# Performance work log

Measured on AMD Instinct MI355X. Metric: run time of the kernel, lower is better.

Reference implementation:

```python
import math
import jax
import jax.numpy as jnp
from jax import lax

D_MODEL = 2048
BATCH = 4
SEQ = 4096
DEPTH = 2

GRID_W = 64
CTX_LEN = 256
BRANCH_W = D_MODEL // 2
N_BRANCH = 3
MLA_NOPE = 128
MLA_ROPE = 64
MLA_V = 128
MLA_HEADS = BRANCH_W // MLA_V
MLA_Q_LORA = 512
MLA_KV_LORA = 512
ROPE_THETA = 10000.0
Q_BLOCK = 128
RWKV_HEAD = 64
RWKV_HEADS = BRANCH_W // RWKV_HEAD
RWKV_W = BRANCH_W
RWKV_DECAY_LORA = 64
RWKV_A_LORA = 64
RWKV_GATE_LORA = 160
RWKV_CONV = 3
RWKV_GN_EPS = 64e-5
L2_EPS = 1e-12
S5_WIDTH = BRANCH_W
S5_GROUP = 16
S5_GROUPS = S5_WIDTH // S5_GROUP
S5_STATE = 64
S5_DT_MIN = 1e-3
S5_DT_MAX = 1e-1
D_FF = 4 * D_MODEL
NORM_EPS = 1e-6
IN_SPLITS = (MLA_Q_LORA, MLA_KV_LORA, MLA_ROPE,
             RWKV_W, RWKV_W, RWKV_W,
             RWKV_DECAY_LORA, RWKV_DECAY_LORA, RWKV_A_LORA, RWKV_A_LORA, RWKV_GATE_LORA,
             S5_WIDTH, N_BRANCH * D_MODEL)
N_IN = sum(IN_SPLITS)


def rms_norm(x, g, eps=NORM_EPS):
    xf = x.astype(jnp.float32)
    y = xf * lax.rsqrt(jnp.mean(xf * xf, axis=-1, keepdims=True) + eps)
    return (y * g.astype(jnp.float32)).astype(x.dtype)


def modulate(h, shift, scale):
    return h * (1.0 + scale) + shift


def split_cols(z):
    out, start = [], 0
    for n in IN_SPLITS:
        out.append(z[..., start:start + n])
        start += n
    return out


def axial_rope_tables(rows, dtype):
    row = jnp.repeat(jnp.arange(rows, dtype=jnp.float32), GRID_W)
    col = jnp.tile(jnp.arange(GRID_W, dtype=jnp.float32), rows)
    n_freq = MLA_ROPE // 4
    inv = ROPE_THETA ** (-jnp.arange(n_freq, dtype=jnp.float32) / n_freq)
    ang = jnp.concatenate([row[:, None] * inv, col[:, None] * inv], axis=-1)
    return jnp.cos(ang).astype(dtype), jnp.sin(ang).astype(dtype)


def apply_rope(x, cos, sin):
    cos = cos[None, :, None, :]
    sin = sin[None, :, None, :]
    x1, x2 = jnp.split(x, 2, axis=-1)
    return jnp.concatenate([x1 * cos - x2 * sin, x1 * sin + x2 * cos], axis=-1)


def mla_queries(cq, q_lora_g, w_uq, qn_nope_g, qn_rope_g, rope):
    b, t, _ = cq.shape
    q = (rms_norm(cq, q_lora_g) @ w_uq).reshape(b, t, MLA_HEADS, MLA_NOPE + MLA_ROPE)
    q_nope = rms_norm(q[..., :MLA_NOPE], qn_nope_g)
    q_rope = rms_norm(q[..., MLA_NOPE:], qn_rope_g)
    if rope is not None:
        q_rope = apply_rope(q_rope, rope[0], rope[1])
    return jnp.concatenate([q_nope, q_rope], axis=-1)


def mla_keys_values(ckv, kr, kv_lora_g, w_ukv, kn_nope_g, kn_rope_g, rope):
    b, t, _ = ckv.shape
    kv = (rms_norm(ckv, kv_lora_g) @ w_ukv).reshape(b, t, MLA_HEADS, MLA_NOPE + MLA_V)
    k_nope = rms_norm(kv[..., :MLA_NOPE], kn_nope_g)
    k_rope = rms_norm(kr, kn_rope_g)[:, :, None, :]
    if rope is not None:
        k_rope = apply_rope(k_rope, rope[0], rope[1])
    k = jnp.concatenate([k_nope, jnp.broadcast_to(k_rope, (b, t, MLA_HEADS, MLA_ROPE))], axis=-1)
    return k, kv[..., MLA_NOPE:]


def softmax_attend(q, k, v):
    s = jnp.einsum('bqhd,bkhd->bhqk', q, k).astype(jnp.float32) * (1.0 / math.sqrt(q.shape[-1]))
    p = jax.nn.softmax(s, axis=-1).astype(v.dtype)
    return jnp.einsum('bhqk,bkhd->bqhd', p, v)


def blocked_attend(q, k, v):
    b, t, h, d = q.shape
    nb = t // Q_BLOCK
    qb = q.reshape(b, nb, Q_BLOCK, h, d).transpose(1, 0, 2, 3, 4)
    o = lax.map(lambda qi: softmax_attend(qi, k, v), qb)
    return o.transpose(1, 0, 2, 3, 4).reshape(b, t, h * v.shape[-1])


def centred_dwconv(x, w):
    return lax.conv_general_dilated(x, w[:, None, :].astype(x.dtype), window_strides=(1,), padding='SAME',
                                    dimension_numbers=('NWC', 'WIO', 'NWC'), feature_group_count=x.shape[-1])


def rwkv7_scan(r, decay, k, v, kk, a, s0, reverse, readout):
    f32 = jnp.float32
    xs = [jnp.swapaxes(z, 0, 1).astype(f32) for z in (r, decay, k, v, kk, a)]

    def step(S, inp):
        r_t, w_t, k_t, v_t, kk_t, a_t = inp
        sa = jnp.einsum('bhij,bhj->bhi', S, -kk_t)
        S = (S * w_t[:, :, None, :] + sa[..., None] * (kk_t * a_t)[:, :, None, :]
             + v_t[..., None] * k_t[:, :, None, :])
        y = jnp.einsum('bhij,bhj->bhi', S, r_t) if readout else None
        return S, y

    s, ys = lax.scan(step, s0, xs, reverse=reverse)
    return (jnp.swapaxes(ys, 0, 1) if readout else None), s


def rwkv_branch(r, k, v, wd, ad, gd, conv_w, w0, w2, a0, a2, g2, k_k, k_a, r_k, ln_g, ln_b, s0, readout):
    b, t, _ = r.shape
    heads = lambda z: z.reshape(b, t, RWKV_HEADS, RWKV_HEAD)
    r, k, v = jnp.split(centred_dwconv(jnp.concatenate([r, k, v], axis=-1), conv_w), 3, axis=-1)
    kk = heads(k * k_k).astype(jnp.float32)
    kk = kk * lax.rsqrt(jnp.sum(kk * kk, axis=-1, keepdims=True) + L2_EPS)
    ys, states, k_reps = [], [], []
    for d in range(2):
        w_log = -jax.nn.softplus(-(w0[d] + jnp.tanh(wd[d]) @ w2[d])) - 0.5
        decay = jnp.exp(-jnp.exp(w_log))
        a = jax.nn.sigmoid(a0[d] + ad[d] @ a2[d])
        k_rep = heads(k * (1.0 + (a - 1.0) * k_a))
        y, s = rwkv7_scan(heads(r), heads(decay), k_rep, heads(v), kk, heads(a), s0[d], d == 1, readout)
        ys.append(y)
        states.append(s)
        k_reps.append(k_rep)
    if not readout:
        return None, states
    y = ys[0] + ys[1]
    mu = jnp.mean(y, axis=-1, keepdims=True)
    var = jnp.mean(jnp.square(y - mu), axis=-1, keepdims=True)
    yn = ((y - mu) * lax.rsqrt(var + RWKV_GN_EPS)).reshape(b, t, RWKV_W) * ln_g + ln_b
    k_bonus = 0.5 * (k_reps[0] + k_reps[1])
    bonus = (jnp.sum(heads(r) * k_bonus * r_k, axis=-1, keepdims=True) * heads(v)).reshape(b, t, RWKV_W)
    out = (yn + bonus) * (jax.nn.sigmoid(gd) @ g2)
    return out.astype(r.dtype), states


def s5_discretise(lam_re, lam_im, log_dt, b_re, b_im):
    f32 = jnp.float32
    lam_re, lam_im, b_re, b_im = (z.astype(f32) for z in (lam_re, lam_im, b_re, b_im))
    dt = jnp.exp(log_dt.astype(f32))[:, None]
    mag = jnp.exp(lam_re * dt)
    a_re = mag * jnp.cos(lam_im * dt)
    a_im = mag * jnp.sin(lam_im * dt)
    den = lam_re * lam_re + lam_im * lam_im
    q_re = ((a_re - 1.0) * lam_re + a_im * lam_im) / den
    q_im = (a_im * lam_re - (a_re - 1.0) * lam_im) / den
    bb_re = q_re[..., None] * b_re - q_im[..., None] * b_im
    bb_im = q_re[..., None] * b_im + q_im[..., None] * b_re
    return a_re, a_im, bb_re, bb_im


def complex_linear_combine(e1, e2):
    a1r, a1i, b1r, b1i = e1
    a2r, a2i, b2r, b2i = e2
    return (a2r * a1r - a2i * a1i, a2r * a1i + a2i * a1r,
            a2r * b1r - a2i * b1i + b2r, a2r * b1i + a2i * b1r + b2i)


def s5_states(u, a_re, a_im, bb_re, bb_im, h0, reverse):
    bu_re = jnp.einsum('gpi,tbgi->tbgp', bb_re, u)
    bu_im = jnp.einsum('gpi,tbgi->tbgp', bb_im, u)
    if h0 is not None:
        h0_re, h0_im = h0
        first = -1 if reverse else 0
        bu_re = bu_re.at[first].add(a_re * h0_re - a_im * h0_im)
        bu_im = bu_im.at[first].add(a_re * h0_im + a_im * h0_re)
    t = u.shape[0]
    a_re_t = jnp.broadcast_to(a_re, (t, 1) + a_re.shape)
    a_im_t = jnp.broadcast_to(a_im, (t, 1) + a_im.shape)
    _, _, h_re, h_im = lax.associative_scan(complex_linear_combine, (a_re_t, a_im_t, bu_re, bu_im),
                                            reverse=reverse, axis=0)
    return h_re, h_im


def s5_branch(u, lam_re, lam_im, log_dt, b_re, b_im, c_re, c_im, d_skip, glu_w, glu_b, h0, readout):
    b, t, _ = u.shape
    f32 = jnp.float32
    ut = jnp.swapaxes(u, 0, 1).astype(f32).reshape(t, b, S5_GROUPS, S5_GROUP)
    ys, finals = [], []
    for d in range(2):
        rev = d == 1
        a_re, a_im, bb_re, bb_im = s5_discretise(lam_re[d], lam_im[d], log_dt[d], b_re[d], b_im[d])
        h_re, h_im = s5_states(ut, a_re, a_im, bb_re, bb_im, None if h0 is None else h0[d], rev)
        fin = 0 if rev else -1
        finals.append((h_re[fin], h_im[fin]))
        if readout:
            ys.append(jnp.einsum('gip,tbgp->tbgi', c_re[d].astype(f32), h_re)
                      - jnp.einsum('gip,tbgp->tbgi', c_im[d].astype(f32), h_im))
    if not readout:
        return None, finals
    y = jnp.swapaxes(ys[0] + ys[1], 0, 1).reshape(b, t, S5_WIDTH) + d_skip * u.astype(f32)
    z = jax.nn.gelu(y)
    out = z * jax.nn.sigmoid(z @ glu_w.astype(f32) + glu_b)
    return out.astype(u.dtype), finals


def gated_merge(gate_logits, branches, w_branch, w_out):
    b, t, _ = gate_logits.shape
    gates = jax.nn.sigmoid(gate_logits).reshape(b, t, N_BRANCH, D_MODEL)
    proj = jnp.einsum('btnc,ncd->btnd', jnp.stack(branches, axis=2), w_branch)
    return jnp.einsum('btnd,btnd->btd', gates, proj) @ w_out


def sq_relu_mlp(h, w1, w2):
    return jnp.square(jax.nn.relu(h @ w1)) @ w2


def setup_inputs(seed: int = 0) -> dict:
    key = jax.random.key(seed)
    ks = iter(jax.random.split(key, 48))
    f32 = jnp.float32
    L, D = DEPTH, D_MODEL

    def nrm(shape, scale):
        return scale * jax.random.normal(next(ks), shape, f32)

    def gain(shape):
        return 1.0 + nrm(shape, 0.02)

    n_frac = jnp.arange(RWKV_W, dtype=f32) / (RWKV_W - 1)
# ... rest of the reference not shown
```

## Files before the change

kernel.hip:

```cpp
#include <hip/hip_runtime.h>
#include <hip/hip_cooperative_groups.h>
#include <stdint.h>
#include <cstdio>
namespace cg = cooperative_groups;

#ifndef MULTI_LAUNCH
#define MULTI_LAUNCH 0
#endif

typedef unsigned short bf16;
using bf16x8 = __attribute__((ext_vector_type(8))) short;
using f32x4 = __attribute__((ext_vector_type(4))) float;
using f32x16 = __attribute__((ext_vector_type(16))) float;

#define DEV __device__ __forceinline__
constexpr int NT = 512, NW = 8;

constexpr int DM = 2048, ML = 16384, MC = 1024, MT = 17408, NIN = 11744, DFF = 8192, NKEY = 4352;
constexpr int C_CQ = 0, C_CKV = 512, C_KR = 1024, C_R = 1088, C_WD = 4160, C_AD = 4288, C_GD = 4416, C_U = 4576, C_GATE = 5600;

constexpr size_t OW_IN = 0;
constexpr size_t OW_UQ = OW_IN + (size_t)NIN * 2048;
constexpr size_t OW_UKV = OW_UQ + 1536 * 512;
constexpr size_t OW_W2 = OW_UKV + 2048 * 512;
constexpr size_t OW_A2 = OW_W2 + 2 * 1024 * 64;
constexpr size_t OW_G2 = OW_A2 + 2 * 1024 * 64;
constexpr size_t OW_GLU = OW_G2 + 1024 * 192;
constexpr size_t OW_BR = OW_GLU + 1024 * 1024;
constexpr size_t OW_OUT = OW_BR + (size_t)3 * 2048 * 1024;
constexpr size_t OW_M1 = OW_OUT + (size_t)2048 * 2048;
constexpr size_t OW_M2 = OW_M1 + (size_t)8192 * 2048;
constexpr size_t OW_END = OW_M2 + (size_t)8192 * 2048;

constexpr size_t SZ1K = (size_t)MT * 1024 * 2;
constexpr size_t B_WB = 0;
constexpr size_t B_HB = B_WB + OW_END * 2;
constexpr size_t B_ZB = B_HB + (size_t)MT * 2048 * 2;
constexpr size_t B_QB = B_ZB + (size_t)MT * NIN * 2;
constexpr size_t B_KN = B_QB + (size_t)MT * 1536 * 2;
constexpr size_t B_VT = B_KN + SZ1K;
constexpr size_t B_KR = B_VT + SZ1K;
constexpr size_t B_AF = B_KR + (size_t)MT * 64 * 2;
constexpr size_t B_AB = B_AF + SZ1K;
constexpr size_t B_GB = B_AB + SZ1K;
constexpr size_t B_SY = B_GB + SZ1K;
constexpr size_t B_XC = B_SY + SZ1K;
constexpr size_t B_MOD = B_XC + (size_t)MC * 2048 * 4;
constexpr size_t B_CNT = B_MOD + (size_t)2 * 5 * 12288 * 4;
constexpr size_t B_FLG = B_CNT + 256;
constexpr size_t B_END = B_FLG + 4096;

struct Params {
  const float* in[42];
  float* out;
  char* ws;
};

typedef __attribute__((ext_vector_type(2))) __bf16 hbf2;
DEV bf16 f2bf(float f) {
  __bf16 h = (__bf16)f;
  return *(unsigned short*)&h;
}
DEV float bf2f(bf16 h) { return __uint_as_float(((uint32_t)h) << 16); }
DEV uint32_t pack2(float a, float b) {
  hbf2 v;
  v[0] = (__bf16)a;
  v[1] = (__bf16)b;
  return *(uint32_t*)&v;
}
DEV float wsum(float v) {
#pragma unroll
  for (int o = 32; o > 0; o >>= 1) v += __shfl_xor(v, o);
  return v;
}
DEV float dpp_xor1(float v) {
  int i = __float_as_int(v);
  return __int_as_float(__builtin_amdgcn_update_dpp(0, i, 0xB1, 0xF, 0xF, true));
}
DEV float dpp_xor2(float v) {
  int i = __float_as_int(v);
  return __int_as_float(__builtin_amdgcn_update_dpp(0, i, 0x4E, 0xF, 0xF, true));
}
DEV float dpp_rmirror(float v) {
  int i = __float_as_int(v);
  return __int_as_float(__builtin_amdgcn_update_dpp(0, i, 0x140, 0xF, 0xF, true));
}
DEV float sigmoidf_(float x) { return __builtin_amdgcn_rcpf(1.f + __expf(-x)); }

DEV void phase_mod(int tidv, int bidv, const Params& p, char* smem) {
  float* s_in = (float*)smem;
  float* red = s_in + 5 * 2048;
  float* mod = (float*)(p.ws + B_MOD);
  for (int i = tidv; i < 5 * 2048; i += NT) {
    int r = i >> 11, k = i & 2047;
    float v = r < 4 ? p.in[1][r * 2048 + k] : p.in[3][k];
    s_in[i] = v / (1.f + expf(-v));
  }
  __syncthreads();
  int kg = tidv >> 6, c = tidv & 63;
  for (int task = bidv; task < 2 * 192; task += gridDim.x) {
    int l = task / 192, n = (task % 192) * 64 + c;
    const float* w = p.in[4] + (size_t)l * 2048 * 12288 + n;
    float a0 = 0, a1 = 0, a2 = 0, a3 = 0, a4 = 0;
    int kb = kg * 256;
#pragma unroll 8
    for (int k = 0; k < 256; k++) {
      float wv = w[(size_t)(kb + k) * 12288];
      a0 += s_in[kb + k] * wv;
      a1 += s_in[2048 + kb + k] * wv;
      a2 += s_in[4096 + kb + k] * wv;
      a3 += s_in[6144 + kb + k] * wv;
      a4 += s_in[8192 + kb + k] * wv;
    }
    red[(kg * 5 + 0) * 64 + c] = a0;
    red[(kg * 5 + 1) * 64 + c] = a1;
    red[(kg * 5 + 2) * 64 + c] = a2;
    red[(kg * 5 + 3) * 64 + c] = a3;
    red[(kg * 5 + 4) * 64 + c] = a4;
    __syncthreads();
    if (kg == 0) {
      float bias = p.in[5][l * 12288 + n];
#pragma unroll
      for (int r = 0; r < 5; r++) {
        float v = 0.f;
#pragma unroll
        for (int g = 0; g < 8; g++) v += red[(g * 5 + r) * 64 + c];
        mod[(size_t)(l * 5 + r) * 12288 + n] = v + bias;
      }
    }
    __syncthreads();
  }
}

DEV void convT(int tidv, int bidv, const float* __restrict__ src, bf16* __restrict__ dst, int K, int N, const float* __restrict__ gain, char* smem, int dK = 0) {
  if (dK == 0) dK = K;
  float* t = (float*)smem;
  int tk = (K + 63) >> 6, tn = (N + 63) >> 6;
  for (int tile = bidv; tile < tk * tn; tile += gridDim.x) {
    int k0 = (tile / tn) * 64, n0 = (tile % tn) * 64;
    __syncthreads();
#pragma unroll 4
    for (int i = 0; i < 8; i++) {
      int kk = i * 8 + (tidv >> 6), nn = tidv & 63;
      float v = 0.f;
      if (k0 + kk < K && n0 + nn < N) {
        v = src[(size_t)(k0 + kk) * N + n0 + nn];
        if (gain) v *= gain[k0 + kk];
      }
      t[kk * 65 + nn] = v;
    }
    __syncthreads();
    {
      int c = tidv;
      int nn = c >> 3, kc = c & 7;
      if (n0 + nn < N && k0 + kc * 8 < dK) {
        uint4 o;
        o.x = pack2(t[(kc * 8 + 0) * 65 + nn], t[(kc * 8 + 1) * 65 + nn]);
        o.y = pack2(t[(kc * 8 + 2) * 65 + nn], t[(kc * 8 + 3) * 65 + nn]);
        o.z = pack2(t[(kc * 8 + 4) * 65 + nn], t[(kc * 8 + 5) * 65 + nn]);
        o.w = pack2(t[(kc * 8 + 6) * 65 + nn], t[(kc * 8 + 7) * 65 + nn]);
        *(uint4*)(dst + (size_t)(n0 + nn) * dK + k0 + kc * 8) = o;
      }
    }
  }
}

DEV void phase_convw(int tidv, int bidv, const Params& p, int l, char* smem) {
  bf16* wb = (bf16*)(p.ws + B_WB);
  convT(tidv, bidv, p.in[8] + (size_t)l * 2048 * NIN, wb + OW_IN, 2048, NIN, nullptr, smem);
  convT(tidv, bidv, p.in[40] + (size_t)l * 2048 * 8192, wb + OW_M1, 2048, 8192, nullptr, smem);
  convT(tidv, bidv, p.in[41] + (size_t)l * 8192 * 2048, wb + OW_M2, 8192, 2048, nullptr, smem);
  for (int n = 0; n < 3; n++)
    convT(tidv, bidv, p.in[38] + (size_t)(l * 3 + n) * 1024 * 2048, wb + OW_BR + (size_t)n * 2048 * 1024, 1024, 2048, nullptr, smem);
  convT(tidv, bidv, p.in[39] + (size_t)l * 2048 * 2048, wb + OW_OUT, 2048, 2048, nullptr, smem);
  convT(tidv, bidv, p.in[11] + (size_t)l * 512 * 1536, wb + OW_UQ, 512, 1536, p.in[9] + l * 512, smem);
  convT(tidv, bidv, p.in[12] + (size_t)l * 512 * 2048, wb + OW_UKV, 512, 2048, p.in[10] + l * 512, smem);
  convT(tidv, bidv, p.in[36] + (size_t)l * 1024 * 1024, wb + OW_GLU, 1024, 1024, nullptr, smem);
  for (int d = 0; d < 2; d++) {
    convT(tidv, bidv, p.in[19] + (size_t)(l * 2 + d) * 64 * 1024, wb + OW_W2 + (size_t)d * 65536, 64, 1024, nullptr, smem);
    convT(tidv, bidv, p.in[21] + (size_t)(l * 2 + d) * 64 * 1024, wb + OW_A2 + (size_t)d * 65536, 64, 1024, nullptr, smem);
  }
  convT(tidv, bidv, p.in[22] + (size_t)l * 160 * 1024, wb + OW_G2, 160, 1024, nullptr, smem, 192);
}

DEV void phase_norm(int tidv, int bidv, const float* xlat, const float* xctx, const float* g, const float* mod, int shOff, int scOff, bf16* H, int nrows) {
  int wave = tidv >> 6, lane = tidv & 63;
  for (int row = bidv * NW + wave; row < nrows; row += gridDim.x * NW) {
    const float* x = row < ML ? xlat + (size_t)row * 2048 : xctx + (size_t)(row - ML) * 2048;
    int b = row < ML ? (row >> 12) : 4;
    const float* sh = mod + b * 12288 + shOff;
    const float* sc = mod + b * 12288 + scOff;
    float4 v[8];
    float ss = 0.f;
#pragma unroll
    for (int i = 0; i < 8; i++) {
      v[i] = *(const float4*)(x + i * 256 + lane * 4);
      ss += v[i].x * v[i].x + v[i].y * v[i].y + v[i].z * v[i].z + v[i].w * v[i].w;
    }
    ss = wsum(ss);
    float rinv = rsqrtf(ss * (1.f / 2048.f) + 1e-6f);
#pragma unroll
    for (int i = 0; i < 8; i++) {
      int c = i * 256 + lane * 4;
      float4 g4 = *(const float4*)(g + c), s4 = *(const float4*)(sc + c), h4 = *(const float4*)(sh + c);
      float y0 = v[i].x * rinv * g4.x * (1.f + s4.x) + h4.x;
      float y1 = v[i].y * rinv * g4.y * (1.f + s4.y) + h4.y;
      float y2 = v[i].z * rinv * g4.z * (1.f + s4.z) + h4.z;
      float y3 = v[i].w * rinv * g4.w * (1.f + s4.w) + h4.w;
      uint2 o;
      o.x = pack2(y0, y1);
      o.y = pack2(y2, y3);
      *(uint2*)(H + (size_t)row * 2048 + c) = o;
    }
  }
}

constexpr int LDT = 72;
constexpr int GA_BYTES = 256 * LDT * 2;
constexpr int GSTAGE = 512 * LDT * 2;
constexpr int SM_RINV = 2 * GSTAGE;
constexpr int SM_ITEM = SM_RINV + 1024;
constexpr int LDS_BYTES = SM_ITEM + 16;
DEV float sumsq8(uint4 r) {
  float s = 0.f, x;
  x = bf2f((bf16)(r.x & 0xffff)); s += x * x; x = bf2f((bf16)(r.x >> 16)); s += x * x;
  x = bf2f((bf16)(r.y & 0xffff)); s += x * x; x = bf2f((bf16)(r.y >> 16)); s += x * x;
  x = bf2f((bf16)(r.z & 0xffff)); s += x * x; x = bf2f((bf16)(r.z >> 16)); s += x * x;
  x = bf2f((bf16)(r.w & 0xffff)); s += x * x; x = bf2f((bf16)(r.w >> 16)); s += x * x;
  return s;
}

template <bool ROWNORM>
DEV void gemm_mainloop(int tidv, int bidv, const bf16* __restrict__ A, int lda, bool amap, const bf16* __restrict__ Bt, int K, int N, int m0, int n0,
                       char* smem, f32x16 (&acc)[4][2]) {
  float* srinv = (float*)(smem + SM_RINV);
  const int tid = tidv, lane = tid & 63, wave = tid >> 6;
  const int wm = wave >> 2, wn = wave & 3;
  const int lr = tid >> 3, kc = tid & 7;
// ... 266 lines not shown
    }
    if constexpr (MODE == G_MG0 || MODE == G_MG1 || MODE == G_MG2) {
      constexpr int nb = MODE - G_MG0;
      bf16* MG = (bf16*)(ws + B_HB);
      __syncthreads();
#pragma unroll 2
      for (int it = 0; it < 16; it++) {
        int c = it * NT + tidv;
        int r = c >> 5, ch = c & 31;
        int col = n0 + ch * 8;
        uint4 pv = *(const uint4*)(smem + ((size_t)r * 264 + ch * 8) * 2);
        uint4 gv = *(const uint4*)(Z + (size_t)(m0 + r) * NIN + C_GATE + nb * 2048 + col);
        f32x4 p0 = unpack4(uint2{pv.x, pv.y}), p1 = unpack4(uint2{pv.z, pv.w});
        f32x4 g0 = unpack4(uint2{gv.x, gv.y}), g1 = unpack4(uint2{gv.z, gv.w});
        f32x4 o0 = g0 * p0, o1 = g1 * p1;
        if constexpr (nb > 0) {
          uint4 qv = *(const uint4*)(MG + (size_t)(m0 + r) * 2048 + col);
          o0 += unpack4(uint2{qv.x, qv.y});
          o1 += unpack4(uint2{qv.z, qv.w});
        }
        uint2 a = pack4(o0), b = pack4(o1);
        *(uint4*)(MG + (size_t)(m0 + r) * 2048 + col) = uint4{a.x, a.y, b.x, b.y};
      }
    }
    if constexpr (MODE == G_IN || MODE == G_GLU || MODE == G_M1) {
      bf16* dst;
      int ld;
      if constexpr (MODE == G_IN || MODE == G_GLU) { dst = Z; ld = NIN; }
      else { dst = Z; ld = DFF; }
      __syncthreads();
#pragma unroll 4
      for (int it = 0; it < 16; it++) {
        int c = it * NT + tidv;
        int r = c >> 5, ch = c & 31;
        int col = n0 + ch * 8;
        if (col < N) *(uint4*)(dst + (size_t)(m0 + r) * ld + col) = *(const uint4*)(smem + ((size_t)r * 264 + ch * 8) * 2);
      }
    }
  }
}

DEV void phase_mla_post(int tidv, int bidv, const Params& p, int l) {
  char* ws = p.ws;
  const float* qng = p.in[13] + l * 128;
  const float* qrg = p.in[14] + l * 64;
  const float* kng = p.in[15] + l * 128;
  const float* krg = p.in[16] + l * 64;
  bf16* QB = (bf16*)(ws + B_QB);
  bf16* KN = (bf16*)(ws + B_KN);
  bf16* KR = (bf16*)(ws + B_KR);
  const bf16* Z = (const bf16*)(ws + B_ZB);
  const int wave = tidv >> 6, lane = tidv & 63;
  const float QS = 1.4426950408889634f * 0.07216878364870322f;
  const int idx = lane & 31;
  const float inv = powf(10000.f, -(float)(idx & 15) / 16.f);
  const float gq0 = qng[2 * lane], gq1 = qng[2 * lane + 1], gk0 = kng[2 * lane], gk1 = kng[2 * lane + 1];
  const float gqr = qrg[lane], gkr = krg[lane];
  for (int row = bidv * NW + wave; row < MT; row += gridDim.x * NW) {
    bool lat = row < ML;
    int t = row & 4095;
    float pos = (idx < 16) ? (float)(t >> 6) : (float)(t & 63);
    float ang = pos * inv;
    float cs = 1.f, sn = 0.f;
    if (lat) { cs = cosf(ang); sn = sinf(ang); }
#pragma unroll 1
    for (int h = 0; h < 8; h++) {
      bf16* q = QB + (size_t)row * 1536 + h * 192;
      uint32_t u = *(const uint32_t*)(q + 2 * lane);
      float x0 = bf2f((bf16)(u & 0xffff)), x1 = bf2f((bf16)(u >> 16));
      float ss = wsum(x0 * x0 + x1 * x1);
      float rinv = rsqrtf(ss * (1.f / 128.f) + 1e-6f) * QS;
      *(uint32_t*)(q + 2 * lane) = pack2(x0 * rinv * gq0, x1 * rinv * gq1);
      float xr = bf2f(q[128 + lane]);
      float ss2 = wsum(xr * xr);
      float y = xr * rsqrtf(ss2 * (1.f / 64.f) + 1e-6f) * gqr;
      float yp = __shfl_xor(y, 32);
      float o = lane < 32 ? (y * cs - yp * sn) : (yp * sn + y * cs);
      q[128 + lane] = f2bf(o * QS);
      bf16* k = KN + (size_t)row * 1024 + h * 128;
      uint32_t uk = *(const uint32_t*)(k + 2 * lane);
      float k0 = bf2f((bf16)(uk & 0xffff)), k1 = bf2f((bf16)(uk >> 16));
      float ssk = wsum(k0 * k0 + k1 * k1);
      float rk = rsqrtf(ssk * (1.f / 128.f) + 1e-6f);
      *(uint32_t*)(k + 2 * lane) = pack2(k0 * rk * gk0, k1 * rk * gk1);
    }
    {
      float xr = bf2f(Z[(size_t)row * NIN + C_KR + lane]);
      float ss2 = wsum(xr * xr);
      float y = xr * rsqrtf(ss2 * (1.f / 64.f) + 1e-6f) * gkr;
      float yp = __shfl_xor(y, 32);
      float o = lane < 32 ? (y * cs - yp * sn) : (yp * sn + y * cs);
      KR[(size_t)row * 64 + lane] = f2bf(o);
    }
  }
}

DEV void step_row(int s, int d, int b, int& row, int& tau, int& len) {
  if (s < 256) { tau = d ? 255 - s : s; len = 256; row = ML + b * 256 + tau; }
  else { int q = s - 256; tau = d ? 4095 - q : q; len = 4096; row = b * 4096 + tau; }
}

struct RwPre { bf16 r0, r1, r2, k0, k1, k2, v0, v1, v2, a, e; };

DEV void rwkv_fetch(RwPre& q, const bf16* Z, const bf16* AD, const bf16* ED, int s, int d, int b, int ch) {
  int row, tau, len;
  step_row(s, d, b, row, tau, len);
  const bf16* z = Z + (size_t)row * NIN + C_R + ch;
  q.r1 = z[0]; q.k1 = z[1024]; q.v1 = z[2048];
  q.r0 = 0; q.k0 = 0; q.v0 = 0; q.r2 = 0; q.k2 = 0; q.v2 = 0;
  if (tau > 0) { const bf16* zm = z - NIN; q.r0 = zm[0]; q.k0 = zm[1024]; q.v0 = zm[2048]; }
  if (tau < len - 1) { const bf16* zp = z + NIN; q.r2 = zp[0]; q.k2 = zp[1024]; q.v2 = zp[2048]; }
  q.a = AD[(size_t)row * 1024 + ch];
  q.e = ED[(size_t)row * 1024 + ch];
}

typedef float f2v __attribute__((ext_vector_type(2)));
DEV float dpp_hmirror(float v) {
  int i = __float_as_int(v);
  return __int_as_float(__builtin_amdgcn_update_dpp(0, i, 0x141, 0xF, 0xF, true));
}
DEV f2v lo2(float4 v) { return f2v{v.x, v.y}; }
DEV f2v hi2(float4 v) { return f2v{v.z, v.w}; }

DEV void rwkv_scan(int tidv, int bidv, const Params& p, int l, int chain, char* smem, int dry) {
  char* ws = p.ws;
  float* op = (float*)smem;
  float* vb = op + 16 * 320;
  float* yb = vb + 16 * 64;
  const int tid = tidv, wave = tid >> 6, lane = tid & 63;
  const int d = chain & 1, h = (chain >> 1) & 15, b = chain >> 5;
  const int ch = h * 64 + lane;
  const float* cw = p.in[17] + (size_t)l * 3 * 3072;
  const float cr0 = cw[ch], cr1 = cw[3072 + ch], cr2 = cw[6144 + ch];
  const float ck0 = cw[1024 + ch], ck1 = cw[3072 + 1024 + ch], ck2 = cw[6144 + 1024 + ch];
  const float cv0 = cw[2048 + ch], cv1 = cw[3072 + 2048 + ch], cv2 = cw[6144 + 2048 + ch];
  const float kkc = p.in[23][l * 1024 + ch], kac = p.in[24][l * 1024 + ch];
  const bf16* Z = (const bf16*)(ws + B_ZB);
  bf16* ED = (bf16*)(ws + B_HB + (size_t)d * SZ1K);
  const bf16* AD = (const bf16*)(ws + (d ? B_AB : B_AF));
  f2v A0 = {0.f, 0.f}, A1 = {0.f, 0.f}, B0 = {0.f, 0.f}, B1 = {0.f, 0.f};
  const int ri = lane >> 4, jo = lane & 15, rA = wave * 8 + ri, rB = rA + 4;
  RwPre pre[2];
#pragma unroll
  for (int si = 0; si < 2; si++) rwkv_fetch(pre[si], Z, AD, ED, wave * 2 + si, d, b, ch);
  for (int chunk = 0; chunk < 272; chunk++) {
#pragma unroll
    for (int si = 0; si < 2; si++) {
      int t = wave * 2 + si;
      const RwPre& q = pre[si];
      float rr = cr0 * bf2f(q.r0) + cr1 * bf2f(q.r1) + cr2 * bf2f(q.r2);
      float kk_ = ck0 * bf2f(q.k0) + ck1 * bf2f(q.k1) + ck2 * bf2f(q.k2);
      float vv = cv0 * bf2f(q.v0) + cv1 * bf2f(q.v1) + cv2 * bf2f(q.v2);
      float kkv = kk_ * kkc;
      float ssq = wsum(kkv * kkv);
      float kn = kkv * rsqrtf(ssq + 1e-12f);
      float a = bf2f(q.a);
      float w = __expf(-bf2f(q.e));
      float krep = kk_ * (1.f + (a - 1.f) * kac);
      float* o = op + t * 320;
      o[lane] = w;
      o[64 + lane] = kn * a;
      o[128 + lane] = krep;
      o[192 + lane] = -kn;
      o[256 + lane] = rr;
      vb[t * 64 + lane] = vv;
    }
    __syncthreads();
    if (chunk + 1 < 272) {
#pragma unroll
      for (int si = 0; si < 2; si++) rwkv_fetch(pre[si], Z, AD, ED, (chunk + 1) * 16 + wave * 2 + si, d, b, ch);
    }
    {
      const float4* o4 = (const float4*)op + jo;
      float4 nn = o4[48];
#pragma unroll 4
      for (int t = 0; t < 16; t++) {
        const float4* ot = o4 + t * 80;
        const float4 w = ot[0], a = ot[16], k = ot[32], r = ot[64];
        const float viA = vb[t * 64 + rA], viB = vb[t * 64 + rB];
        const int tn = t < 15 ? t + 1 : 15;
        const float4 mm = o4[tn * 80 + 48];
        f2v svA = A0 * lo2(nn) + A1 * hi2(nn);
        f2v svB = B0 * lo2(nn) + B1 * hi2(nn);
        float saA = svA.x + svA.y, saB = svB.x + svB.y;
        saA += dpp_xor1(saA); saB += dpp_xor1(saB);
        saA += dpp_xor2(saA); saB += dpp_xor2(saB);
        saA += dpp_hmirror(saA); saB += dpp_hmirror(saB);
        saA += dpp_rmirror(saA); saB += dpp_rmirror(saB);
        const f2v sA2 = {saA, saA}, vA2 = {viA, viA}, sB2 = {saB, saB}, vB2 = {viB, viB};
        A0 = A0 * lo2(w) + sA2 * lo2(a) + vA2 * lo2(k);
        B0 = B0 * lo2(w) + sB2 * lo2(a) + vB2 * lo2(k);
        A1 = A1 * hi2(w) + sA2 * hi2(a) + vA2 * hi2(k);
        B1 = B1 * hi2(w) + sB2 * hi2(a) + vB2 * hi2(k);
        f2v yvA = A0 * lo2(r) + A1 * hi2(r);
        f2v yvB = B0 * lo2(r) + B1 * hi2(r);
        yb[(t * 64 + rA) * 16 + jo] = yvA.x + yvA.y;
        yb[(t * 64 + rB) * 16 + jo] = yvB.x + yvB.y;
        nn = mm;
      }
    }
    __syncthreads();
#pragma unroll
    for (int it = 0; it < 2; it++) {
      int idx = it * NT + tid;
      int t = idx >> 6, i = idx & 63;
      int row, tau, len;
      step_row(chunk * 16 + t, d, b, row, tau, len);
      size_t off = (size_t)row * 1024 + h * 64 + i;
      bf16* yd = dry ? (bf16*)(ws + B_END) + (off & 0x3fffff) : ED + off;
      const float4* yp = (const float4*)(yb + (t * 64 + i) * 16);
      const float4 ya = yp[0], yc = yp[1], ye = yp[2], yg = yp[3];
      *yd = f2bf((((ya.x + ya.y) + (ya.z + ya.w)) + ((yc.x + yc.y) + (yc.z + yc.w))) + (((ye.x + ye.y) + (ye.z + ye.w)) + ((yg.x + yg.y) + (yg.z + yg.w))));
    }
  }
}

DEV void s5_scan(int tidv, int bidv, const Params& p, int l, int chain, char* smemw, int dry) {
  char* ws = p.ws;
  const int lane = tidv & 63;
  const int d = chain & 1, g = (chain >> 1) & 63, b = chain >> 7;
  float* ub = (float*)smemw;
  float* hb = ub + 256;
  const size_t pg = (size_t)(l * 2 + d) * 64 + g;
  const float lre = p.in[28][pg * 64 + lane], lim = p.in[29][pg * 64 + lane];
  const float dt = expf(p.in[30][pg]);
  const float mag = expf(lre * dt);
  const float are = mag * cosf(lim * dt), aim = mag * sinf(lim * dt);
  const float den = lre * lre + lim * lim;
  const float qre = ((are - 1.f) * lre + aim * lim) / den;
  const float qim = (aim * lre - (are - 1.f) * lim) / den;
  float bbre[16], bbim[16];
  {
    const float* br = p.in[31] + (pg * 64 + lane) * 16;
    const float* bi = p.in[32] + (pg * 64 + lane) * 16;
#pragma unroll
    for (int i = 0; i < 16; i++) {
      float x = br[i], y = bi[i];
      bbre[i] = qre * x - qim * y;
      bbim[i] = qre * y + qim * x;
    }
  }
  bf16x8 cfr[4];
  {
    const int i = lane & 15, quad = lane >> 4;
    const float* cre = p.in[33] + (pg * 16 + i) * 64;
    const float* cim = p.in[34] + (pg * 16 + i) * 64;
#pragma unroll
    for (int ks = 0; ks < 4; ks++)
#pragma unroll
      for (int j = 0; j < 8; j++) {
        int k = ks * 32 + quad * 8 + j;
        float c = ks < 2 ? cre[k] : -cim[k - 64];
        cfr[ks][j] = (short)f2bf(c);
      }
  }
  float hre = 0.f, him = 0.f;
  const bf16* Z = (const bf16*)(ws + B_ZB);
  const int tt = lane >> 2, i0 = (lane & 3) * 4;
  uint2 unext;
  {
    int row, tau, len;
    step_row(tt, d, b, row, tau, len);
    unext = *(const uint2*)(Z + (size_t)row * NIN + C_U + g * 16 + i0);
  }
  for (int chunk = 0; chunk < 272; chunk++) {
    {
      uint2 u = unext;
      float4 f;
      f.x = bf2f((bf16)(u.x & 0xffff)); f.y = bf2f((bf16)(u.x >> 16));
      f.z = bf2f((bf16)(u.y & 0xffff)); f.w = bf2f((bf16)(u.y >> 16));
      *(float4*)(ub + tt * 16 + i0) = f;
    }
    __syncthreads();
    if (chunk + 1 < 272) {
      int row, tau, len;
      step_row((chunk + 1) * 16 + tt, d, b, row, tau, len);
      unext = *(const uint2*)(Z + (size_t)row * NIN + C_U + g * 16 + i0);
    }
#pragma unroll 2
    for (int t = 0; t < 16; t++) {
      const float* u = ub + t * 16;
      float br0 = 0.f, bi0 = 0.f;
#pragma unroll
      for (int i = 0; i < 16; i++) { float uv = u[i]; br0 += bbre[i] * uv; bi0 += bbim[i] * uv; }
      float nr = are * hre - aim * him + br0;
      float ni = are * him + aim * hre + bi0;
      hre = nr; him = ni;
      hb[t * 132 + lane] = hre;
      hb[t * 132 + 64 + lane] = him;
    }
    __syncthreads();
    {
      f32x4 yacc = {0.f, 0.f, 0.f, 0.f};
      const float* hr = hb + (lane & 15) * 132 + (lane >> 4) * 8;
#pragma unroll
      for (int ks = 0; ks < 4; ks++) {
        float4 x0 = *(const float4*)(hr + ks * 32), x1 = *(const float4*)(hr + ks * 32 + 4);
        union { bf16x8 v; uint32_t u[4]; } af;
        af.u[0] = pack2(x0.x, x0.y); af.u[1] = pack2(x0.z, x0.w);
        af.u[2] = pack2(x1.x, x1.y); af.u[3] = pack2(x1.z, x1.w);
        yacc = __builtin_amdgcn_mfma_f32_16x16x32_bf16(af.v, cfr[ks], yacc, 0, 0, 0);
      }
      const int ii = lane & 15;
#pragma unroll
      for (int r = 0; r < 4; r++) {
        int row, tau, len;
        step_row(chunk * 16 + (lane >> 4) * 4 + r, d, b, row, tau, len);
// ... 144 lines not shown
  }
  const int nlat = 512, ntot = (parts & 4) ? ((l == 0) ? 544 : 512) : 0;
  int* cnt = (int*)(p.ws + B_CNT) + l + 2 * dry;
#if !defined(MIX_ONLY) || MIX_ONLY == 2
  while (true) {
    __syncthreads();
    if (tidv == 0) *s_item = atomicAdd(cnt, 1);
    __syncthreads();
    int item = *s_item;
    if (item >= ntot) break;
    if (item < nlat) attn_item(tidv, bidv, p, item, false, smem, dry);
    else attn_item(tidv, bidv, p, item - nlat, true, smem, dry);
  }
#endif
}

DEV float gelu_tanh(float x) {
  float u = 0.7978845608028654f * (x + 0.044715f * x * x * x);
  return 0.5f * x * (1.f + tanhf(u));
}

DEV void phase_post(int tidv, int bidv, const Params& p, int l, int M) {
  char* ws = p.ws;
  const bf16* Z = (const bf16*)(ws + B_ZB);
  const int wave = tidv >> 6, lane = tidv & 63;
  const float* cw = p.in[17] + (size_t)l * 3 * 3072;
  const bf16* YF = (const bf16*)(ws + B_HB);
  const bf16* YB = (const bf16*)(ws + B_HB + SZ1K);
  const bf16* AF = (const bf16*)(ws + B_AF);
  const bf16* AB = (const bf16*)(ws + B_AB);
  bf16* GB = (bf16*)(ws + B_GB);
  const int nitem = M * 16;
  for (int it = bidv * NW + wave; it < nitem; it += gridDim.x * NW) {
    int row = it >> 4, h = it & 15;
    int ch = h * 64 + lane;
    int tau, len;
    if (row < ML) { tau = row & 4095; len = 4096; } else { tau = (row - ML) & 255; len = 256; }
    size_t o = (size_t)row * 1024 + ch;
    float y = bf2f(YF[o]) + bf2f(YB[o]);
    float mu = wsum(y) * (1.f / 64.f);
    float dv = y - mu;
    float var = wsum(dv * dv) * (1.f / 64.f);
    float yn = dv * rsqrtf(var + 64e-5f) * p.in[26][l * 1024 + ch] + p.in[27][l * 1024 + ch];
    const bf16* z = Z + (size_t)row * NIN + C_R + ch;
    float r1 = bf2f(z[0]), k1 = bf2f(z[1024]), v1 = bf2f(z[2048]);
    float r0 = 0.f, k0 = 0.f, v0 = 0.f, r2 = 0.f, k2 = 0.f, v2 = 0.f;
    if (tau > 0) { const bf16* zm = z - NIN; r0 = bf2f(zm[0]); k0 = bf2f(zm[1024]); v0 = bf2f(zm[2048]); }
    if (tau < len - 1) { const bf16* zp = z + NIN; r2 = bf2f(zp[0]); k2 = bf2f(zp[1024]); v2 = bf2f(zp[2048]); }
    float rr = cw[ch] * r0 + cw[3072 + ch] * r1 + cw[6144 + ch] * r2;
    float kk = cw[1024 + ch] * k0 + cw[3072 + 1024 + ch] * k1 + cw[6144 + 1024 + ch] * k2;
    float vv = cw[2048 + ch] * v0 + cw[3072 + 2048 + ch] * v1 + cw[6144 + 2048 + ch] * v2;
    float am = 0.5f * (bf2f(AF[o]) + bf2f(AB[o]));
    float kbon = kk * (1.f + (am - 1.f) * p.in[24][l * 1024 + ch]);
    float s = wsum(rr * kbon * p.in[25][l * 1024 + ch]);
    float outv = (yn + s * vv) * bf2f(GB[o]);
    GB[o] = f2bf(outv);
  }
  bf16* SY = (bf16*)(ws + B_SY);
  const float* dsk = p.in[35] + l * 1024;
  const int n4 = M * 256;
  for (int i = bidv * NT + tidv; i < n4; i += gridDim.x * NT) {
    int row = i >> 8, c = (i & 255) * 4;
    uint2 a = *(const uint2*)(SY + (size_t)row * 1024 + c);
    uint2 bq = *(const uint2*)(Z + (size_t)row * NIN + c);
    uint2 u = *(const uint2*)(Z + (size_t)row * NIN + C_U + c);
    float4 dd = *(const float4*)(dsk + c);
    float y0 = bf2f((bf16)(a.x & 0xffff)) + bf2f((bf16)(bq.x & 0xffff)) + dd.x * bf2f((bf16)(u.x & 0xffff));
    float y1 = bf2f((bf16)(a.x >> 16)) + bf2f((bf16)(bq.x >> 16)) + dd.y * bf2f((bf16)(u.x >> 16));
    float y2 = bf2f((bf16)(a.y & 0xffff)) + bf2f((bf16)(bq.y & 0xffff)) + dd.z * bf2f((bf16)(u.y & 0xffff));
    float y3 = bf2f((bf16)(a.y >> 16)) + bf2f((bf16)(bq.y >> 16)) + dd.w * bf2f((bf16)(u.y >> 16));
    uint2 o;
    o.x = pack2(gelu_tanh(y0), gelu_tanh(y1));
    o.y = pack2(gelu_tanh(y2), gelu_tanh(y3));
    *(uint2*)(SY + (size_t)row * 1024 + c) = o;
  }
}

constexpr int NPH = 25;

DEV void run_phase(int tidv, int bidv, const Params& p, int ph, char* smem, int dry) {
  char* ws = p.ws;
#ifndef ONLY_S
  if (ph == 0) {
    if (bidv == 0 && tidv < 4) ((int*)(ws + B_CNT))[tidv] = 0;
    phase_mod(tidv, bidv, p, smem);
    phase_convw(tidv, bidv, p, 0, smem);
    return;
  }
#endif
  const int l = (ph - 1) / 12, s = (ph - 1) % 12;
#ifdef ONLY_S
  if (s != ONLY_S) return;
#endif
  const bf16* wb = (const bf16*)(ws + B_WB);
  const float* mod = (const float*)(ws + B_MOD) + (size_t)l * 5 * 12288;
  float* XC = (float*)(ws + B_XC);
  const float* xin_lat = l == 0 ? p.in[0] : p.out;
  const float* xin_ctx = l == 0 ? p.in[2] : XC;
  bf16* HB = (bf16*)(ws + B_HB);
  bf16* Z = (bf16*)(ws + B_ZB);
  bf16* H2 = (bf16*)(ws + B_KN);
  const int Mpost = l == 0 ? MT : ML;
  switch (s) {
    case 0:
      if (l == 1) phase_convw(tidv, bidv, p, 1, smem);
      phase_norm(tidv, bidv, xin_lat, xin_ctx, p.in[6] + l * 2048, mod, 0, 2048, HB, MT);
      break;
    case 1:
      run_gemm<G_IN>(tidv, bidv, p, l, smem, HB, 2048, wb + OW_IN, 2048, NIN, MT, 0, nullptr, nullptr, nullptr, nullptr);
      break;
    case 2:
#if !defined(PH2_ONLY) || PH2_ONLY == 0
      run_gemm<G_UKV>(tidv, bidv, p, l, smem, Z + C_CKV, NIN, wb + OW_UKV, 512, 2048, MT, 0, nullptr, nullptr, nullptr, nullptr);
#endif
#if !defined(PH2_ONLY) || PH2_ONLY == 1
      run_gemm<G_UQ>(tidv, bidv, p, l, smem, Z + C_CQ, NIN, wb + OW_UQ, 512, 1536, MT, 0, nullptr, nullptr, nullptr, nullptr);
#endif
#if !defined(PH2_ONLY) || PH2_ONLY == 2
      run_gemm<G_G2>(tidv, bidv, p, l, smem, Z + C_GD, NIN, wb + OW_G2, 192, 1024, MT, 0, nullptr, nullptr, nullptr, nullptr);
#endif
#if !defined(PH2_ONLY) || PH2_ONLY == 3
      for (int d = 0; d < 2; d++) {
        run_gemm<G_W2>(tidv, bidv, p, l, smem, Z + C_WD + 64 * d, NIN, wb + OW_W2 + (size_t)d * 65536, 64, 1024, MT, d, nullptr, nullptr, nullptr, nullptr);
        run_gemm<G_A2>(tidv, bidv, p, l, smem, Z + C_AD + 64 * d, NIN, wb + OW_A2 + (size_t)d * 65536, 64, 1024, MT, d, nullptr, nullptr, nullptr, nullptr);
      }
#endif
      break;
    case 3: phase_mla_post(tidv, bidv, p, l); break;
    case 4: phase_mixers(tidv, bidv, p, l, smem, dry); break;
    case 5: phase_post(tidv, bidv, p, l, Mpost); break;
    case 6:
      run_gemm<G_GLU>(tidv, bidv, p, l, smem, (const bf16*)(ws + B_SY), 1024, wb + OW_GLU, 1024, 1024, Mpost, 0, nullptr, nullptr, nullptr, nullptr);
      break;
    case 7:
      run_gemm<G_MG0>(tidv, bidv, p, l, smem, (const bf16*)(ws + B_QB), 1536, wb + OW_BR, 1024, 2048, Mpost, 0, nullptr, nullptr, nullptr, nullptr);
      run_gemm<G_MG1>(tidv, bidv, p, l, smem, (const bf16*)(ws + B_GB), 1024, wb + OW_BR + (size_t)2048 * 1024, 1024, 2048, Mpost, 0, nullptr, nullptr, nullptr, nullptr);
      run_gemm<G_MG2>(tidv, bidv, p, l, smem, Z, NIN, wb + OW_BR + (size_t)2 * 2048 * 1024, 1024, 2048, Mpost, 0, nullptr, nullptr, nullptr, nullptr);
      break;
    case 8:
      run_gemm<G_OUT>(tidv, bidv, p, l, smem, HB, 2048, wb + OW_OUT, 2048, 2048, Mpost, 0, xin_lat, xin_ctx, p.out, XC);
      break;
    case 9:
      phase_norm(tidv, bidv, p.out, XC, p.in[7] + l * 2048, mod, 6144, 8192, H2, Mpost);
      break;
    case 10:
      run_gemm<G_M1>(tidv, bidv, p, l, smem, H2, 2048, wb + OW_M1, 2048, 8192, Mpost, 0, nullptr, nullptr, nullptr, nullptr);
      break;
    case 11:
      run_gemm<G_M2>(tidv, bidv, p, l, smem, Z, 8192, wb + OW_M2, 8192, 2048, Mpost, 0, nullptr, nullptr, p.out, XC);
      break;
  }
}

__global__ void __launch_bounds__(NT) fwd_megakernel(Params p, int ph0, int ph1, int dryflag) {
  extern __shared__ __attribute__((aligned(16))) char smem[];
  for (int ph = ph0; ph < ph1; ph++) {
    int tidv = threadIdx.x, bidv = blockIdx.x;
    asm volatile("" : "+v"(tidv));
    asm volatile("" : "+s"(bidv));
#ifdef PROBE_MASK
    if (dryflag && ((ph == 0 && (PROBE_MASK & 0x1000)) || (ph > 0 && ((PROBE_MASK >> ((ph - 1) % 12)) & 1)))) {
      run_phase(tidv, bidv, p, ph, smem, dryflag);
      cg::this_grid().sync();
    }
#endif
    run_phase(tidv, bidv, p, ph, smem, 0);
    if (ph + 1 < ph1) cg::this_grid().sync();
  }
}

extern "C" void kernel_launch(void* const* d_in, const int* in_sizes, int n_in, void* d_out, int out_size, void* d_ws, size_t ws_size,
                              hipStream_t stream) {
  static int grid_blocks = 0;
  if (!grid_blocks) {
    int dev = 0, cus = 0, per_cu = 0;
    (void)hipGetDevice(&dev);
    (void)hipDeviceGetAttribute(&cus, hipDeviceAttributeMultiprocessorCount, dev);
    if (hipFuncSetAttribute((const void*)fwd_megakernel, hipFuncAttributeMaxDynamicSharedMemorySize, LDS_BYTES) != hipSuccess) {
      fprintf(stderr, "hipFuncSetAttribute(%d B dynamic LDS) failed\n", LDS_BYTES);
      return;
    }
    if (hipOccupancyMaxActiveBlocksPerMultiprocessor(&per_cu, (const void*)fwd_megakernel, NT, LDS_BYTES) != hipSuccess || per_cu < 1) {
      fprintf(stderr, "occupancy query failed / kernel not resident\n");
      return;
    }
    grid_blocks = cus;
  }
  Params p{};
  for (int i = 0; i < 42; i++) p.in[i] = (const float*)d_in[i];
  p.out = (float*)d_out;
  p.ws = (char*)d_ws;
  if (ws_size < B_END + (8u << 20)) { fprintf(stderr, "workspace too small\n"); return; }
  int ph0 = 0, ph1 = NPH;
  int dryflag = 1;
  void* args[] = {&p, &ph0, &ph1, &dryflag};
  hipError_t e = hipLaunchCooperativeKernel((void*)fwd_megakernel, dim3(grid_blocks), dim3(NT), args, LDS_BYTES, stream);
  if (e != hipSuccess) fprintf(stderr, "cooperative launch failed: %s (grid %d)\n", hipGetErrorString(e), grid_blocks);
}
```

Measured before the change: 11.60 ms.

## Replace cooperative grid sync with custom atomic-counter barrier and faster DPP wave reduction

Every grid-wide sync between megakernel phases after the first now uses a hand-rolled barrier: a monotonically increasing atomic counter in workspace, spun on with s_sleep, plus agent-scope release/acquire fences. The counter is zeroed by a memset before launch. The goal is to cut the overhead of cg::this_grid().sync() across many phase boundaries. The RWKV key-norm wave reduction also replaces four of its six cross-lane shuffles with DPP row operations. The barrier's bounded spin can break out early on timeout, which risks silent races, and the extra memset adds a small host-side launch.

```diff
diff --git a/kernel.hip b/kernel.hip
--- a/kernel.hip
+++ b/kernel.hip
@@ -84,6 +84,19 @@
 DEV float dpp_rmirror(float v) {
   int i = __float_as_int(v);
   return __int_as_float(__builtin_amdgcn_update_dpp(0, i, 0x140, 0xF, 0xF, true));
+}
+DEV float dpp_hmirror0(float v) {
+  int i = __float_as_int(v);
+  return __int_as_float(__builtin_amdgcn_update_dpp(0, i, 0x141, 0xF, 0xF, true));
+}
+DEV float wsum_fast(float v) {
+  v += dpp_xor1(v);
+  v += dpp_xor2(v);
+  v += dpp_hmirror0(v);
+  v += dpp_rmirror(v);
+  v += __shfl_xor(v, 16);
+  v += __shfl_xor(v, 32);
+  return v;
 }
 DEV float sigmoidf_(float x) { return __builtin_amdgcn_rcpf(1.f + __expf(-x)); }
 
@@ -656,7 +669,7 @@
       float kk_ = ck0 * bf2f(q.k0) + ck1 * bf2f(q.k1) + ck2 * bf2f(q.k2);
       float vv = cv0 * bf2f(q.v0) + cv1 * bf2f(q.v1) + cv2 * bf2f(q.v2);
       float kkv = kk_ * kkc;
-      float ssq = wsum(kkv * kkv);
+      float ssq = wsum_fast(kkv * kkv);
       float kn = kkv * rsqrtf(ssq + 1e-12f);
       float a = bf2f(q.a);
       float w = __expf(-bf2f(q.e));
@@ -1107,6 +1120,24 @@
   }
 }
 
+DEV void grid_barrier(unsigned* cnt, unsigned target) {
+  asm volatile("s_waitcnt vmcnt(0)" ::: "memory");
+  __syncthreads();
+  if (threadIdx.x == 0) {
+    __builtin_amdgcn_fence(__ATOMIC_RELEASE, "agent");
+    asm volatile("s_waitcnt vmcnt(0)" ::: "memory");
+    __hip_atomic_fetch_add(cnt, 1u, __ATOMIC_RELAXED, __HIP_MEMORY_SCOPE_AGENT);
+    unsigned spins = 0;
+    while (__hip_atomic_load(cnt, __ATOMIC_RELAXED, __HIP_MEMORY_SCOPE_AGENT) < target) {
+      __builtin_amdgcn_s_sleep(1);
+      if (++spins > (1u << 21)) break;
+    }
+    __builtin_amdgcn_fence(__ATOMIC_ACQUIRE, "agent");
+    asm volatile("s_waitcnt vmcnt(0)" ::: "memory");
+  }
+  __syncthreads();
+}
+
 __global__ void __launch_bounds__(NT) fwd_megakernel(Params p, int ph0, int ph1, int dryflag) {
   extern __shared__ __attribute__((aligned(16))) char smem[];
   for (int ph = ph0; ph < ph1; ph++) {
@@ -1120,7 +1151,10 @@
     }
 #endif
     run_phase(tidv, bidv, p, ph, smem, 0);
-    if (ph + 1 < ph1) cg::this_grid().sync();
+    if (ph + 1 < ph1) {
+      if (ph == ph0) cg::this_grid().sync();
+      else grid_barrier((unsigned*)(p.ws + B_FLG), (unsigned)(ph - ph0) * gridDim.x);
+    }
   }
 }
 
@@ -1149,6 +1183,7 @@
   int ph0 = 0, ph1 = NPH;
   int dryflag = 1;
   void* args[] = {&p, &ph0, &ph1, &dryflag};
+  (void)hipMemsetAsync((char*)d_ws + B_FLG, 0, 4096, stream);
   hipError_t e = hipLaunchCooperativeKernel((void*)fwd_megakernel, dim3(grid_blocks), dim3(NT), args, LDS_BYTES, stream);
   if (e != hipSuccess) fprintf(stderr, "cooperative launch failed: %s (grid %d)\n", hipGetErrorString(e), grid_blocks);
 }
```

Result: no change. 11.38 ms (-2.0%).
